# Optimization experiments

Hardware: AMD Instinct MI355X
Metric: run time of the kernel (lower is better)

The kernel has to match this reference:

```python
import jax
import jax.numpy as jnp
from jax import lax
import numpy as np


D_MODEL = 1024
BATCH = 16
SEQ = 2048
DEPTH = 4

GRID_W = 64
CTX_LEN = 256
HEAD_DIM = 64
MIX_WIDTH = D_MODEL
NA_HEADS = 8
NA_WIN_R = 8
NA_WIN_C = 16
NA_QCOLS = 16
NA_KCOLS = NA_QCOLS + NA_WIN_C
MLA_HEADS = 8
MLA_Q_RANK = 384
MLA_KV_RANK = 256
MLA_NOPE = 64
MLA_ROPE = 32
MLA_V = 64
ATTN_BLOCK = 128
SWA_Q_HEADS = 16
SWA_KV_HEADS = 2
SWA_WINDOW = 128
SWA_BLOCK = 128
D_FF = 2816
CONV_W = 3
ROPE_BASE = 10000.0
LN_EPS = 1e-6
RMS_EPS = 1e-6
NEG = -1e30
DEEPNORM_ALPHA = (2 * DEPTH) ** 0.25
DEEPNORM_BETA = (8 * DEPTH) ** -0.25
N_EVEN = (DEPTH + 1) // 2
N_ODD = DEPTH // 2
NA_WIDTH = NA_HEADS * HEAD_DIM
EVEN_SPLITS = [NA_WIDTH, 2 * NA_WIDTH, 3 * NA_WIDTH, 3 * NA_WIDTH + MLA_Q_RANK, 3 * NA_WIDTH + MLA_Q_RANK + MLA_KV_RANK]
EVEN_IN = 3 * NA_WIDTH + MLA_Q_RANK + MLA_KV_RANK + MLA_ROPE
ODD_SPLITS = [SWA_Q_HEADS * HEAD_DIM, (SWA_Q_HEADS + SWA_KV_HEADS) * HEAD_DIM]
ODD_IN = (SWA_Q_HEADS + 2 * SWA_KV_HEADS) * HEAD_DIM


def layer_norm(x):
    xf = x.astype(jnp.float32)
    mu = jnp.mean(xf, axis=-1, keepdims=True)
    var = jnp.mean(jnp.square(xf - mu), axis=-1, keepdims=True)
    return ((xf - mu) * lax.rsqrt(var + LN_EPS)).astype(x.dtype)


def rms_norm(x, g):
    xf = x.astype(jnp.float32)
    y = xf * lax.rsqrt(jnp.mean(jnp.square(xf), axis=-1, keepdims=True) + RMS_EPS)
    return y.astype(x.dtype) * g


def modulate(h, shift, scale):
    return h * (1 + scale) + shift


def axial_rope(n_tokens, rot_dim, dtype):
    axis_dim = rot_dim // 2
    t = jnp.arange(n_tokens)
    row = (t // GRID_W).astype(jnp.float32)[:, None]
    col = (t % GRID_W).astype(jnp.float32)[:, None]
    inv_freq = ROPE_BASE ** (-jnp.arange(0, axis_dim, 2, dtype=jnp.float32) / axis_dim)
    ar, ac = row * inv_freq, col * inv_freq
    ang = jnp.concatenate([ar, ar, ac, ac], axis=-1)
    return jnp.cos(ang).astype(dtype), jnp.sin(ang).astype(dtype)


def _rotate_half(v):
    a, b = jnp.split(v, 2, axis=-1)
    return jnp.concatenate([-b, a], axis=-1)


def apply_rope(x, cos, sin):
    xr, xc = jnp.split(x, 2, axis=-1)
    return x * cos + jnp.concatenate([_rotate_half(xr), _rotate_half(xc)], axis=-1) * sin


def dense_attention(q, k, v):
    B, T, H, dh = q.shape
    s = jnp.einsum('bqhd,bkhd->bhqk', q, k).astype(jnp.float32) * dh ** -0.5
    p = jax.nn.softmax(s, axis=-1).astype(v.dtype)
    return jnp.einsum('bhqk,bkhd->bqhd', p, v).reshape(B, T, H * dh)


def _na_column_tables():
    n_cb = GRID_W // NA_QCOLS
    q_col = np.arange(GRID_W).reshape(n_cb, NA_QCOLS)
    k_start = np.clip(np.arange(n_cb) * NA_QCOLS - NA_WIN_C // 2, 0, GRID_W - NA_KCOLS)
    k_col = k_start[:, None] + np.arange(NA_KCOLS)
    w_start = np.clip(q_col - NA_WIN_C // 2, 0, GRID_W - NA_WIN_C)
    kc = k_col[:, None, :]
    col_ok = (kc >= w_start[..., None]) & (kc < w_start[..., None] + NA_WIN_C)
    dcol_idx = np.clip(kc - q_col[..., None] + NA_WIN_C - 1, 0, 2 * NA_WIN_C - 2)
    return k_col, col_ok, dcol_idx


def neighbourhood_attention(q, k, v, k_ctx, v_ctx, rpb):
    B, S, H, dh = q.shape
    rows = S // GRID_W
    kr = min(NA_WIN_R, rows)
    n_cb = GRID_W // NA_QCOLS
    n_loc = kr * NA_KCOLS
    k_col, col_ok, dcol_idx = _na_column_tables()
    scale = dh ** -0.5
    qg = q.reshape(B, rows, n_cb, NA_QCOLS, H, dh)
    kg = k.reshape(B, rows, GRID_W, H, dh)
    vg = v.reshape(B, rows, GRID_W, H, dh)
    rpb_col = rpb[:, :, dcol_idx]
    mask = col_ok[:, :, None, :]

    def one_row(r):
        r0 = jnp.clip(r - NA_WIN_R // 2, 0, rows - kr)
        q_r = lax.dynamic_index_in_dim(qg, r, axis=1, keepdims=False)
        k_blk = lax.dynamic_slice_in_dim(kg, r0, kr, axis=1)[:, :, k_col]
        v_blk = lax.dynamic_slice_in_dim(vg, r0, kr, axis=1)[:, :, k_col]
        drow_idx = r0 + jnp.arange(kr) - r + NA_WIN_R - 1
        bias = jnp.take(rpb_col, drow_idx, axis=1).transpose(0, 2, 3, 1, 4)
        s_loc = jnp.einsum('bnqhd,bmnkhd->bhnqmk', q_r, k_blk) * scale + bias
        s_loc = jnp.where(mask, s_loc.astype(jnp.float32), NEG).reshape(B, H, n_cb, NA_QCOLS, n_loc)
        s_ctx = jnp.einsum('bnqhd,bchd->bhnqc', q_r, k_ctx).astype(jnp.float32) * scale
        p = jax.nn.softmax(jnp.concatenate([s_loc, s_ctx], axis=-1), axis=-1).astype(v.dtype)
        p_loc = p[..., :n_loc].reshape(B, H, n_cb, NA_QCOLS, kr, NA_KCOLS)
        o = (jnp.einsum('bhnqmk,bmnkhd->bnqhd', p_loc, v_blk)
             + jnp.einsum('bhnqc,bchd->bnqhd', p[..., n_loc:], v_ctx))
        return o.reshape(B, GRID_W, H * dh)

    out = lax.map(one_row, jnp.arange(rows))
    return out.swapaxes(0, 1).reshape(B, S, H * dh)


def mla_attention(qn, qr, kn, kr, v):
    B, T = qn.shape[:2]
    s = jnp.einsum('bqhd,bkhd->bhqk', qn, kn) + jnp.einsum('bqhd,bkd->bhqk', qr, kr)
    p = jax.nn.softmax(s.astype(jnp.float32) * (MLA_NOPE + MLA_ROPE) ** -0.5, axis=-1).astype(v.dtype)
    return jnp.einsum('bhqk,bkhd->bqhd', p, v).reshape(B, T, -1)


def mla_latent(qn, qr, kn, kr, v):
    B, S = qn.shape[:2]
    nb = S // ATTN_BLOCK
    blk = lambda t: t.reshape(B, nb, ATTN_BLOCK, *t.shape[2:]).swapaxes(0, 1)
    out = lax.map(lambda a: mla_attention(a[0], a[1], kn, kr, v), (blk(qn), blk(qr)))
    return out.swapaxes(0, 1).reshape(B, S, -1)


def window_gqa_latent(q, k, v, k_ctx, v_ctx, sink):
    B, S, Hq, dh = q.shape
    Hkv = k.shape[2]
    G = Hq // Hkv
    nb = S // SWA_BLOCK
    span = SWA_BLOCK + 2 * SWA_WINDOW
    scale = dh ** -0.5
    qb = q.reshape(B, nb, SWA_BLOCK, Hkv, G, dh).swapaxes(0, 1)
    pad = ((0, 0), (SWA_WINDOW, SWA_WINDOW), (0, 0), (0, 0))
    kp, vp = jnp.pad(k, pad), jnp.pad(v, pad)
    qi = jnp.arange(SWA_BLOCK)[:, None]
    kk = jnp.arange(span)[None, :]
    band = (kk >= qi) & (kk <= qi + 2 * SWA_WINDOW)
    s_sink = jnp.broadcast_to(sink.astype(jnp.float32).reshape(1, Hkv, G, 1, 1), (B, Hkv, G, SWA_BLOCK, 1))

    def one_block(args):
        n, q_n = args
        start = n * SWA_BLOCK
        k_n = lax.dynamic_slice_in_dim(kp, start, span, axis=1)
        v_n = lax.dynamic_slice_in_dim(vp, start, span, axis=1)
        key_pos = start - SWA_WINDOW + kk
        ok = band & (key_pos >= 0) & (key_pos < S)
        s_loc = jnp.einsum('bqhgd,bkhd->bhgqk', q_n, k_n).astype(jnp.float32) * scale
        s_loc = jnp.where(ok, s_loc, NEG)
        s_ctx = jnp.einsum('bqhgd,bchd->bhgqc', q_n, k_ctx).astype(jnp.float32) * scale
        p = jax.nn.softmax(jnp.concatenate([s_loc, s_ctx, s_sink], axis=-1), axis=-1).astype(v.dtype)
        o = (jnp.einsum('bhgqk,bkhd->bqhgd', p[..., :span], v_n)
             + jnp.einsum('bhgqc,bchd->bqhgd', p[..., span:-1], v_ctx))
        return o.reshape(B, SWA_BLOCK, Hq * dh)

    out = lax.map(one_block, (jnp.arange(nb), qb))
    return out.swapaxes(0, 1).reshape(B, S, Hq * dh)


def gqa_sink_dense(q, k, v, sink):
    B, T, Hq, dh = q.shape
    Hkv = k.shape[2]
    G = Hq // Hkv
    qg = q.reshape(B, T, Hkv, G, dh)
    s = jnp.einsum('bqhgd,bkhd->bhgqk', qg, k).astype(jnp.float32) * dh ** -0.5
    s_sink = jnp.broadcast_to(sink.astype(jnp.float32).reshape(1, Hkv, G, 1, 1), (B, Hkv, G, T, 1))
    p = jax.nn.softmax(jnp.concatenate([s, s_sink], axis=-1), axis=-1)[..., :-1].astype(v.dtype)
    return jnp.einsum('bhgqk,bkhd->bqhgd', p, v).reshape(B, T, Hq * dh)


def conv_ffn(h, w_up, b_up, conv_w, conv_b, w_down, b_down):
    T = h.shape[1]
    u = h @ w_up + b_up
    r = CONV_W // 2
    up = jnp.pad(u, ((0, 0), (r, r), (0, 0)))
    u = sum(up[:, i:i + T] * conv_w[i] for i in range(CONV_W)) + conv_b
    a, g = jnp.split(u, 2, axis=-1)
    return (a * jax.nn.silu(g)) @ w_down + b_down


def even_project(z, q_norm_g, w_uq, kv_norm_g, w_ukv):
    B, T, _ = z.shape
    qa, ka, va, cq, ckv, k_rope = jnp.split(z, EVEN_SPLITS, axis=-1)
    heads = lambda t: t.reshape(B, T, NA_HEADS, HEAD_DIM)
    q = (rms_norm(cq, q_norm_g) @ w_uq).reshape(B, T, MLA_HEADS, MLA_NOPE + MLA_ROPE)
    kv = (rms_norm(ckv, kv_norm_g) @ w_ukv).reshape(B, T, MLA_HEADS, MLA_NOPE + MLA_V)
    return (heads(qa), heads(ka), heads(va), q[..., :MLA_NOPE], q[..., MLA_NOPE:],
            kv[..., :MLA_NOPE], k_rope, kv[..., MLA_NOPE:])


def even_mixer(h, h_ctx, w_in, rpb, q_norm_g, w_uq, kv_norm_g, w_ukv, w_out, rope, with_ctx_out):
    cos, sin = rope
    qa, ka, va, qn, qr, kn, kr, vm = even_project(h @ w_in, q_norm_g, w_uq, kv_norm_g, w_ukv)
    qa_c, ka_c, va_c, qn_c, qr_c, kn_c, kr_c, vm_c = even_project(h_ctx @ w_in, q_norm_g, w_uq, kv_norm_g, w_ukv)
    qr = apply_rope(qr, cos[:, None, :], sin[:, None, :])
    kr = apply_rope(kr, cos, sin)
    o_a = neighbourhood_attention(qa, ka, va, ka_c, va_c, rpb)
    o_b = mla_latent(qn, qr, jnp.concatenate([kn, kn_c], axis=1), jnp.concatenate([kr, kr_c], axis=1),
                     jnp.concatenate([vm, vm_c], axis=1))
    y = jnp.concatenate([o_a, o_b], axis=-1) @ w_out
    if not with_ctx_out:
        return y, None
    o_ac = dense_attention(qa_c, ka_c, va_c)
    o_bc = mla_attention(qn_c, qr_c, kn_c, kr_c, vm_c)
    return y, jnp.concatenate([o_ac, o_bc], axis=-1) @ w_out


def odd_project(z):
    B, T, _ = z.shape
    q, k, v = jnp.split(z, ODD_SPLITS, axis=-1)
    return (q.reshape(B, T, SWA_Q_HEADS, HEAD_DIM), k.reshape(B, T, SWA_KV_HEADS, HEAD_DIM),
            v.reshape(B, T, SWA_KV_HEADS, HEAD_DIM))


def odd_mixer(h, h_ctx, w_in, sink, w_out, rope, with_ctx_out):
    cos, sin = rope
    q, k, v = odd_project(h @ w_in)
    q_c, k_c, v_c = odd_project(h_ctx @ w_in)
    q = apply_rope(q, cos[:, None, :], sin[:, None, :])
    k = apply_rope(k, cos[:, None, :], sin[:, None, :])
    y = window_gqa_latent(q, k, v, k_c, v_c, sink) @ w_out
    if not with_ctx_out:
        return y, None
    return y, gqa_sink_dense(q_c, k_c, v_c, sink) @ w_out
# ... rest of the reference not shown
```

## Files before the change

### kernel.hip

```cpp
#include <hip/hip_runtime.h>
#include <hip/hip_cooperative_groups.h>
#include <cstdint>
#include <cstdio>
namespace cg = cooperative_groups;

#ifndef MK_PER_PHASE_LAUNCH
#define MK_PER_PHASE_LAUNCH 0
#endif

#define LAS __attribute__((address_space(3)))
#define GET_TID() int tid_ = threadIdx.x; asm volatile("" : "+v"(tid_)); const int tid = tid_, lane = tid & 63, wid = __builtin_amdgcn_readfirstlane(tid >> 6); const int gw = blockIdx.x * 8 + wid; (void)gw; (void)lane; (void)tid
#ifdef ONLY
#define EN(x) ((x) == ONLY)
#else
#define EN(x) true
#endif
typedef unsigned short bf16_t;
typedef short bf16x8 __attribute__((ext_vector_type(8)));
typedef short s16x4 __attribute__((ext_vector_type(4)));
typedef float f32x4 __attribute__((ext_vector_type(4)));
typedef float f32x16 __attribute__((ext_vector_type(16)));
typedef unsigned u32x4 __attribute__((ext_vector_type(4)));
typedef unsigned u32x2 __attribute__((ext_vector_type(2)));

// ... 93 lines not shown
    Unit cur, nxt; int ui = 0;
    if (!S.next(0, cur)) return;
    f32x4 acc[2][2][4][2];
#pragma unroll
    for (int a = 0; a < 2; ++a)
#pragma unroll
        for (int b = 0; b < 2; ++b)
#pragma unroll
            for (int m = 0; m < 4; ++m)
#pragma unroll
                for (int n = 0; n < 2; ++n) acc[a][b][m][n] = (f32x4){0.f, 0.f, 0.f, 0.f};
    bf16x8 At[4][2], B0[2][2], B1[2][2];
    const char* cA = (const char*)g.A + (size_t)cur.pm * tstepA; const char* cB = (const char*)g.Bt + (size_t)cur.pn * tstepB;
    PG8_STAGE(PG8_SB(0, 0), cB, voffB); PG8_STAGE(PG8_SB(0, 1), cB + hstepB, voffB); PG8_STAGE(PG8_SA(0, 0), cA, voffA); PG8_STAGE(PG8_SA(0, 1), cA + hstepA, voffA);
    if (wr == 1) PG8_BAR;
    PG8_WAIT_V(2); PG8_BAR;
    PG8_STAGE(PG8_SB(1, 0), cB + kstep, voffB); PG8_STAGE(PG8_SA(1, 0), cA + kstep, voffA); PG8_STAGE(PG8_SB(1, 1), cB + hstepB + kstep, voffB);
    PG8_WAIT_V(6); PG8_BAR;
    for (;;) {
        const bool has_next = S.next(ui + 1, nxt);
        const char* nA = has_next ? (const char*)g.A + (size_t)nxt.pm * tstepA : cA; const char* nB = has_next ? (const char*)g.Bt + (size_t)nxt.pn * tstepB : cB;
        for (int t = 0; t < nt; t += 2) {
            const bool last = (t == nt - 2);
            const char* a1 = cA + (size_t)(t + 1) * kstep;
            const char* a2 = last ? nA : cA + (size_t)(t + 2) * kstep; const char* b2 = last ? nB : cB + (size_t)(t + 2) * kstep;
            const char* a3 = a2 + kstep; const char* b3 = b2 + kstep;
            PG8_LDB(B0, 0, 0); PG8_LDB(B1, 0, 1); PG8_SCHED; PG8_LDA(At, 0, 0); PG8_STAGE(PG8_SA(1, 1), a1 + hstepA, voffA);
            PG8_WAIT_V(8); PG8_WAIT_L(0); PG8_BAR; PG8_MMA(0, 0, At, B0); PG8_MMA(0, 1, At, B1); PG8_BAR; PG8_SCHED;
            PG8_LDA(At, 0, 1); PG8_STAGE(PG8_SB(0, 0), b2, voffB); PG8_STAGE(PG8_SB(0, 1), b2 + hstepB, voffB); PG8_STAGE(PG8_SA(0, 0), a2, voffA);
            PG8_WAIT_V(8); PG8_WAIT_L(0); PG8_BAR; PG8_MMA(1, 0, At, B0); PG8_MMA(1, 1, At, B1); PG8_BAR; PG8_SCHED;
            PG8_LDB(B0, 1, 0); PG8_LDB(B1, 1, 1); PG8_SCHED; PG8_LDA(At, 1, 0); PG8_STAGE(PG8_SA(0, 1), a2 + hstepA, voffA);
            PG8_WAIT_V(8); PG8_WAIT_L(0); PG8_BAR; PG8_MMA(0, 0, At, B0); PG8_MMA(0, 1, At, B1); PG8_BAR; PG8_SCHED;
            PG8_LDA(At, 1, 1); PG8_STAGE(PG8_SB(1, 0), b3, voffB); PG8_STAGE(PG8_SB(1, 1), b3 + hstepB, voffB); PG8_STAGE(PG8_SA(1, 0), a3, voffA);
            PG8_WAIT_V(8); PG8_WAIT_L(0); PG8_BAR; PG8_MMA(1, 0, At, B0); PG8_MMA(1, 1, At, B1); PG8_BAR; PG8_SCHED;
        }
        if (wr == 0) PG8_BAR;
        E(acc, cur, wr, wc, fr, fq);
        if (!has_next) break;
#pragma unroll
        for (int a = 0; a < 2; ++a)
#pragma unroll
            for (int b = 0; b < 2; ++b)
#pragma unroll
                for (int m = 0; m < 4; ++m)
#pragma unroll
                    for (int n = 0; n < 2; ++n) acc[a][b][m][n] = (f32x4){0.f, 0.f, 0.f, 0.f};
// ... 19 lines not shown
__device__ __forceinline__ void rope_apply(f32x4& v0, f32x4& v1, int kind, int row, int wc, int fq, const float* tabM, const float* tabS) {
    const int t = row & 2047, gr = t >> 6, gc = t & 63;
    const float* tb; float sgn; f32x4 p0, p1;
    if (kind == 1) {
        const int pos = (fq < 2) ? gr : gc; tb = tabM + pos * 16; sgn = (fq & 1) ? 1.f : -1.f;
#pragma unroll
        for (int e = 0; e < 4; ++e) { p0[e] = __shfl_xor(v0[e], 16); p1[e] = __shfl_xor(v1[e], 16); }
    } else {
        const int pos = (wc & 1) ? gc : gr; tb = tabS + pos * 32 + (fq & 1) * 16; sgn = (fq & 2) ? 1.f : -1.f;
#pragma unroll
        for (int e = 0; e < 4; ++e) { p0[e] = __shfl_xor(v0[e], 32); p1[e] = __shfl_xor(v1[e], 32); }
    }
    const f32x4 c0 = *(const f32x4*)(tb), c1 = *(const f32x4*)(tb + 4), c2 = *(const f32x4*)(tb + 8), c3 = *(const f32x4*)(tb + 12);
    v0[0] = v0[0] * c0[0] + sgn * p0[0] * c0[1]; v0[1] = v0[1] * c0[2] + sgn * p0[1] * c0[3];
    v0[2] = v0[2] * c1[0] + sgn * p0[2] * c1[1]; v0[3] = v0[3] * c1[2] + sgn * p0[3] * c1[3];
    v1[0] = v1[0] * c2[0] + sgn * p1[0] * c2[1]; v1[1] = v1[1] * c2[2] + sgn * p1[1] * c2[3];
    v1[2] = v1[2] * c3[0] + sgn * p1[2] * c3[1]; v1[3] = v1[3] * c3[2] + sgn * p1[3] * c3[3];
}
__device__ __forceinline__ void store_bf16x8(bf16_t* p, f32x4 v0, f32x4 v1) {
    u32x4 w; w.x = cvt_pk_bf16(v0[0], v0[1]); w.y = cvt_pk_bf16(v0[2], v0[3]); w.z = cvt_pk_bf16(v1[0], v1[1]); w.w = cvt_pk_bf16(v1[2], v1[3]);
    *(u32x4*)p = w;
}

struct EpiZ {
    bf16_t* Z; int ldz; int odd; const float* tabM; const float* tabS; float* ssq;
    __device__ __forceinline__ void operator()(const f32x4 (&acc)[2][2][4][2], const Unit& u, int wr_in, int wc_in, int fr_in, int fq_in) const {
        int fr = fr_in, fq = fq_in, wr = wr_in, wc = wc_in; asm volatile("" : "+v"(fr), "+v"(fq), "+s"(wr), "+s"(wc));
        const bool lat = u.pm < 128;
#pragma unroll
        for (int bj = 0; bj < 2; ++bj) {
            const int g32 = u.pn * 8 + bj * 4 + wc;
            if (!odd && g32 >= 48 && g32 < 68) {
#pragma unroll
                for (int ai = 0; ai < 2; ++ai)
#pragma unroll
                    for (int m = 0; m < 4; ++m) {
                        const f32x4 a = acc[ai][bj][m][0], b = acc[ai][bj][m][1];
                        float ss = (a[0] * a[0] + a[1] * a[1]) + (a[2] * a[2] + a[3] * a[3]) + (b[0] * b[0] + b[1] * b[1]) + (b[2] * b[2] + b[3] * b[3]);
                        ss += __shfl_xor(ss, 16); ss += __shfl_xor(ss, 32);
                        if (fq == 0) ssq[(size_t)(u.pm * 256 + ai * 128 + wr * 64 + 4 * fr + m) * 20 + (g32 - 48)] = ss;
                    }
            }
            int rope = 0; float sc = 1.f;
            if (!odd) { if (g32 < 16) sc = QS64; if (g32 == 68 && lat) rope = 1; }
            else { if (g32 < 32) sc = QS64; if (g32 < 36 && lat) rope = 2; }
            const int col0 = g32 * 32 + 8 * fq;
#pragma unroll
            for (int ai = 0; ai < 2; ++ai)
#pragma unroll
                for (int m = 0; m < 4; ++m) {
                    const int row = u.pm * 256 + ai * 128 + wr * 64 + 4 * fr + m;
                    f32x4 v0 = acc[ai][bj][m][0], v1 = acc[ai][bj][m][1];
                    if (rope) rope_apply(v0, v1, rope, row, wc, fq, tabM, tabS);
                    v0 = v0 * sc; v1 = v1 * sc;
                    store_bf16x8(Z + (size_t)row * ldz + col0, v0, v1);
                }
        }
    }
};
struct EpiQK {
    bf16_t* O; int ldo; const float* ssq; int nslot; float invn; int isq; const float* tabM;
    __device__ __forceinline__ void operator()(const f32x4 (&acc)[2][2][4][2], const Unit& u, int wr_in, int wc_in, int fr_in, int fq_in) const {
        int fr = fr_in, fq = fq_in, wr = wr_in, wc = wc_in; asm volatile("" : "+v"(fr), "+v"(fq), "+s"(wr), "+s"(wc));
        const bool lat = u.pm < 128;
        const float sc = isq ? QS96 : 1.f;
#pragma unroll
        for (int ai = 0; ai < 2; ++ai)
#pragma unroll
            for (int m = 0; m < 4; ++m) {
                const int row = u.pm * 256 + ai * 128 + wr * 64 + 4 * fr + m;
                const float* sp = ssq + (size_t)row * 20;
                const f32x4 p0 = *(const f32x4*)(sp), p1 = *(const f32x4*)(sp + 4);
                float ss = (p0[0] + p0[1]) + (p0[2] + p0[3]) + (p1[0] + p1[1]) + (p1[2] + p1[3]);
                if (nslot == 12) { const f32x4 p2 = *(const f32x4*)(sp + 8); ss += (p2[0] + p2[1]) + (p2[2] + p2[3]); }
                const float rs = sc / sqrtf(ss * invn + RMS_EPS);
#pragma unroll
                for (int bj = 0; bj < 2; ++bj) {
                    const int g32 = u.pn * 8 + bj * 4 + wc;
                    const int rope = (isq && lat && (g32 % 3 == 2)) ? 1 : 0;
                    f32x4 v0 = acc[ai][bj][m][0] * rs, v1 = acc[ai][bj][m][1] * rs;
                    if (rope) rope_apply(v0, v1, 1, row, wc, fq, tabM, tabM);
                    store_bf16x8(O + (size_t)row * ldo + g32 * 32 + 8 * fq, v0, v1);
                }
            }
    }
};
struct EpiRes {
    const float* srcL; const float* srcC; float* dstL; float* dstC; const float* gate; const float* bias; const float* stat;
    __device__ __forceinline__ void operator()(const f32x4 (&acc)[2][2][4][2], const Unit& u, int wr_in, int wc_in, int fr_in, int fq_in) const {
        int fr = fr_in, fq = fq_in, wr = wr_in, wc = wc_in; asm volatile("" : "+v"(fr), "+v"(fq), "+s"(wr), "+s"(wc));
        const bool lat = u.pm < 128;
        const int b = lat ? (u.pm >> 3) : 16;
        const float* gp = gate + (size_t)b * 6144;
        const float* src = lat ? srcL : srcC; float* dst = lat ? dstL : dstC;
        const int rbase = (lat ? u.pm : (u.pm - 128)) * 256 + wr * 64 + 4 * fr;
        const int colw = u.pn * 256 + wc * 32 + 8 * fq;
#pragma unroll
        for (int ai = 0; ai < 2; ++ai) {
            float sa[4], sb[4];
#pragma unroll
            for (int m = 0; m < 4; ++m) { sa[m] = ALPHA; sb[m] = 0.f;
                if (stat) { const float2 st = *(const float2*)(stat + 2 * (size_t)(u.pm * 256 + wr * 64 + 4 * fr + ai * 128 + m)); sa[m] = ALPHA * st.y; sb[m] = -sa[m] * st.x; } }
#pragma unroll
            for (int bj = 0; bj < 2; ++bj) {
                const int col0 = colw + bj * 128;
                f32x4 x[4][2];
#pragma unroll
                for (int m = 0; m < 4; ++m) { const float* p = src + (size_t)(rbase + ai * 128 + m) * DM + col0; x[m][0] = *(const f32x4*)(p); x[m][1] = *(const f32x4*)(p + 4); }
                const f32x4 g0 = *(const f32x4*)(gp + col0), g1 = *(const f32x4*)(gp + col0 + 4);
                f32x4 b0 = (f32x4){0.f, 0.f, 0.f, 0.f}, b1 = b0;
                if (bias) { b0 = *(const f32x4*)(bias + col0); b1 = *(const f32x4*)(bias + col0 + 4); }
#pragma unroll
                for (int m = 0; m < 4; ++m) {
                    float* q = dst + (size_t)(rbase + ai * 128 + m) * DM + col0;
                    const f32x4 r0 = x[m][0] * sa[m] + sb[m] + g0 * (acc[ai][bj][m][0] + b0), r1 = x[m][1] * sa[m] + sb[m] + g1 * (acc[ai][bj][m][1] + b1);
                    *(f32x4*)(q) = r0; *(f32x4*)(q + 4) = r1;
                }
                __builtin_amdgcn_sched_barrier(0);
            }
        }
    }
};
__device__ __forceinline__ float dpp_shr1(float v) { return __builtin_bit_cast(float, __builtin_amdgcn_update_dpp(0, __builtin_bit_cast(int, v), 0x111, 0xf, 0xf, true)); }
__device__ __forceinline__ float dpp_shl1(float v) { return __builtin_bit_cast(float, __builtin_amdgcn_update_dpp(0, __builtin_bit_cast(int, v), 0x101, 0xf, 0xf, true)); }
struct EpiUp {
    bf16_t* G; float* halo; const float* b_up; const float* conv_w; const float* conv_b; LAS float* pl;
    __device__ __forceinline__ void operator()(const f32x4 (&acc)[2][2][4][2], const Unit& u, int wr_in, int wc_in, int fr_in, int fq_in) const {
        typedef float f32x2 __attribute__((ext_vector_type(2)));
        int fr = fr_in, fq = fq_in, wr = wr_in, wc = wc_in; asm volatile("" : "+v"(fr), "+v"(fq), "+s"(wr), "+s"(wc));
        const int lane = fq * 16 + fr;
        const int cw0 = u.pn * 128 + wc * 32;
        const int ca0 = cw0 + 8 * fq;
        const int tcol0 = u.pn * 256 + wc * 32 + 8 * fq;
        LAS float* P = pl + (wr * 4 + wc) * 320;
        {
#pragma unroll
            for (int k = 0; k < 5; ++k) { const int idx = lane + 64 * k, p = idx >> 5, c = idx & 31; const int col = cw0 + c + (p >= 5 ? FFH : 0); const int pp = p >= 5 ? p - 5 : p;
                const float v = (pp == 0) ? b_up[col] : (pp == 4) ? conv_b[col] : conv_w[(size_t)(pp - 1) * FF2 + col];
                P[idx] = v; }
        }
#pragma unroll
        for (int ai = 0; ai < 2; ++ai) {
            if (fr == 0 || fr == 15) {
                const int g64 = u.pm * 4 + ai * 2 + wr;
                float* hp = halo + ((size_t)(g64 * 4 + (fr ? 2 : 0))) * FF2 + tcol0;
#pragma unroll
                for (int n = 0; n < 2; ++n) {
                    const f32x4 bua = *(const LAS f32x4*)(P + 8 * fq + 4 * n), bug = *(const LAS f32x4*)(P + 160 + 8 * fq + 4 * n);
                    const f32x4 a0 = fr ? acc[ai][0][2][n] : acc[ai][0][0][n], a1 = fr ? acc[ai][0][3][n] : acc[ai][0][1][n];
                    const f32x4 g0 = fr ? acc[ai][1][2][n] : acc[ai][1][0][n], g1 = fr ? acc[ai][1][3][n] : acc[ai][1][1][n];
                    *(f32x4*)(hp + 4 * n) = a0 + bua; *(f32x4*)(hp + 128 + 4 * n) = g0 + bug;
                    *(f32x4*)(hp + FF2 + 4 * n) = a1 + bua; *(f32x4*)(hp + FF2 + 128 + 4 * n) = g1 + bug;
                }
            }
            u32x4 pk[4];
#pragma unroll
            for (int n = 0; n < 2; ++n)
#pragma unroll
                for (int ep = 0; ep < 2; ++ep) {
                    const int e0 = 2 * ep; const LAS float* pc = P + 8 * fq + 4 * n + e0;
                    const f32x2 bua = *(const LAS f32x2*)(pc), w0a = *(const LAS f32x2*)(pc + 32), w1a = *(const LAS f32x2*)(pc + 64), w2a = *(const LAS f32x2*)(pc + 96), cba = *(const LAS f32x2*)(pc + 128);
                    const f32x2 bug = *(const LAS f32x2*)(pc + 160), w0g = *(const LAS f32x2*)(pc + 192), w1g = *(const LAS f32x2*)(pc + 224), w2g = *(const LAS f32x2*)(pc + 256), cbg = *(const LAS f32x2*)(pc + 288);
                    f32x2 av[4];
// ... 28 lines not shown
            bf16_t* gp = G + (size_t)(u.pm * 256 + ai * 128 + wr * 64 + 4 * fr) * FFH + ca0;
            if (fr != 0) *(u32x4*)(gp) = pk[0];
            *(u32x4*)(gp + FFH) = pk[1];
            *(u32x4*)(gp + 2 * FFH) = pk[2];
            if (fr != 15) *(u32x4*)(gp + 3 * FFH) = pk[3];
        }
    }
};

struct AttnDesc {
    const bf16_t* q; int ldq;
    bf16_t* o; int ldo;
    const bf16_t* k; int ldk;
    const bf16_t* kr; int ldkr;
    const bf16_t* v; int ldv;
    int nloc, loc_row0, ctx_row0;
    int mode;
    int a0, a1, a2;
    float sink;
};
constexpr int ATT_KBUF = 64 * 208, ATT_VOFF = 2 * ATT_KBUF, ATT_RPB = ATT_VOFF + 2 * 8192;
constexpr int ATT2_KSTG = 2 * ATT_KBUF, ATT2_VOFF = 2 * ATT2_KSTG, ATT2_VSTG = 2 * 8192;

__device__ __forceinline__ void attn_unit_mla(LAS unsigned char* lds, const AttnDesc& A, int tid, int wid, int lane) {
    constexpr int KSTR = (96 + 8) * 2, NS = 6;
    const int r32 = lane & 31, h = lane >> 5;
    const int nt = A.nloc + 4, nstg = nt >> 1;
    bf16x8 qf[NS];
#pragma unroll
    for (int s = 0; s < NS; ++s) qf[s] = *(const bf16x8*)(A.q + (size_t)r32 * A.ldq + 16 * s + 8 * h);
    f32x16 o0, o1;
#pragma unroll
    for (int r = 0; r < 16; ++r) { o0[r] = 0.f; o1[r] = 0.f; }
    float mrun = -1e30f, lrun = 0.f;
    const int skey = tid >> 3, sch = tid & 7;
    u32x4 ka, va, kra = (u32x4){0u, 0u, 0u, 0u}, kb_, vb_, krb = (u32x4){0u, 0u, 0u, 0u};
#define MLA_LOAD(KR, VR, KRR, tt) do { const int t1_ = (tt); const int row0_ = (t1_ < A.nloc) ? A.loc_row0 + 64 * t1_ : A.ctx_row0 + 64 * (t1_ - A.nloc); \
        KR = *(const u32x4*)(A.k + (size_t)(row0_ + skey) * A.ldk + 8 * sch); VR = *(const u32x4*)(A.v + (size_t)(row0_ + skey) * A.ldv + 8 * sch); \
        if (tid < 256) KRR = *(const u32x4*)(A.kr + (size_t)(row0_ + (tid >> 2)) * A.ldkr + 8 * (tid & 3)); } while (0)
#define MLA_STORE(KR, VR, KRR, kbp, vbp) do { *(LAS u32x4*)((kbp) + skey * KSTR + sch * 16) = KR; \
        if (tid < 256) *(LAS u32x4*)((kbp) + (tid >> 2) * KSTR + 128 + (tid & 3) * 16) = KRR; \
        *(LAS u32x4*)((vbp) + (sch >> 2) * 4096 + skey * 64 + (sch & 3) * 16) = VR; } while (0)
    MLA_LOAD(ka, va, kra, 0); MLA_LOAD(kb_, vb_, krb, 1);
    const int vtr_off = ((lane & 15) >> 2) * 64 + (16 * ((lane >> 4) & 1) + 4 * (lane & 3)) * 2 + 4 * h * 64;
    for (int st = 0; st < nstg; ++st) {
        LAS unsigned char* kbuf = lds + (st & 1) * ATT2_KSTG;
        LAS unsigned char* vbuf = lds + ATT2_VOFF + (st & 1) * ATT2_VSTG;
        MLA_STORE(ka, va, kra, kbuf, vbuf); MLA_STORE(kb_, vb_, krb, kbuf + ATT_KBUF, vbuf + 8192);
        __syncthreads();
        if (st + 1 < nstg) { MLA_LOAD(ka, va, kra, 2 * st + 2); MLA_LOAD(kb_, vb_, krb, 2 * st + 3); }
        f32x16 s0, s1, s2, s3;
#pragma unroll
        for (int r = 0; r < 16; ++r) { s0[r] = 0.f; s1[r] = 0.f; s2[r] = 0.f; s3[r] = 0.f; }
#pragma unroll
        for (int s = 0; s < NS; ++s) {
            const int co = (16 * s + 8 * h) * 2;
            const bf16x8 k0 = *(const LAS bf16x8*)(kbuf + r32 * KSTR + co);
            const bf16x8 k1 = *(const LAS bf16x8*)(kbuf + (32 + r32) * KSTR + co);
            const bf16x8 k2 = *(const LAS bf16x8*)(kbuf + ATT_KBUF + r32 * KSTR + co);
            const bf16x8 k3 = *(const LAS bf16x8*)(kbuf + ATT_KBUF + (32 + r32) * KSTR + co);
            s0 = __builtin_amdgcn_mfma_f32_32x32x16_bf16(k0, qf[s], s0, 0, 0, 0);
            s1 = __builtin_amdgcn_mfma_f32_32x32x16_bf16(k1, qf[s], s1, 0, 0, 0);
            s2 = __builtin_amdgcn_mfma_f32_32x32x16_bf16(k2, qf[s], s2, 0, 0, 0);
            s3 = __builtin_amdgcn_mfma_f32_32x32x16_bf16(k3, qf[s], s3, 0, 0, 0);
        }
        float m0 = fmaxf(fmaxf(s0[0], s1[0]), fmaxf(s2[0], s3[0]));
#pragma unroll
        for (int r = 1; r < 16; ++r) { m0 = fmaxf(fmaxf(m0, s0[r]), s1[r]); m0 = fmaxf(fmaxf(m0, s2[r]), s3[r]); }
        float mx = fmaxf(m0, __shfl_xor(m0, 32));
        if (__builtin_amdgcn_ballot_w64(mx > mrun + 8.0f) != 0ull) {
            const float mnew = fmaxf(mrun, mx);
            const float alpha = __builtin_amdgcn_exp2f(mrun - mnew);
            mrun = mnew; lrun *= alpha;
#pragma unroll
            for (int r = 0; r < 16; ++r) { o0[r] *= alpha; o1[r] *= alpha; }
        }
        float ra = 0.f, rb = 0.f;
#pragma unroll
        for (int r = 0; r < 16; ++r) { s0[r] = __builtin_amdgcn_exp2f(s0[r] - mrun); s1[r] = __builtin_amdgcn_exp2f(s1[r] - mrun); s2[r] = __builtin_amdgcn_exp2f(s2[r] - mrun); s3[r] = __builtin_amdgcn_exp2f(s3[r] - mrun);
            ra += s0[r] + s1[r]; rb += s2[r] + s3[r]; }
        lrun += ra + rb;
#define MLA_PACK(S, q) __builtin_bit_cast(bf16x8, (u32x4){cvt_pk_bf16_m(S[8 * (q) + 0], S[8 * (q) + 1]), cvt_pk_bf16_m(S[8 * (q) + 2], S[8 * (q) + 3]), cvt_pk_bf16_m(S[8 * (q) + 4], S[8 * (q) + 5]), cvt_pk_bf16_m(S[8 * (q) + 6], S[8 * (q) + 7])})
#define MLA_PV(PF, vbp, ks) do { const LAS unsigned char* vp = (vbp) + vtr_off + (ks) * 16 * 64; \
            const s16x4 a0 = __builtin_bit_cast(s16x4, __builtin_amdgcn_ds_read_tr16_b64_v4i16((LAS s16x4*)(vp))); \
            const s16x4 a1 = __builtin_bit_cast(s16x4, __builtin_amdgcn_ds_read_tr16_b64_v4i16((LAS s16x4*)(vp + 8 * 64))); \
            const s16x4 c0 = __builtin_bit_cast(s16x4, __builtin_amdgcn_ds_read_tr16_b64_v4i16((LAS s16x4*)(vp + 4096))); \
            const s16x4 c1 = __builtin_bit_cast(s16x4, __builtin_amdgcn_ds_read_tr16_b64_v4i16((LAS s16x4*)(vp + 4096 + 8 * 64))); \
            const bf16x8 va_ = (bf16x8){a0[0], a0[1], a0[2], a0[3], a1[0], a1[1], a1[2], a1[3]}; \
            const bf16x8 vc_ = (bf16x8){c0[0], c0[1], c0[2], c0[3], c1[0], c1[1], c1[2], c1[3]}; \
            o0 = __builtin_amdgcn_mfma_f32_32x32x16_bf16(va_, PF, o0, 0, 0, 0); o1 = __builtin_amdgcn_mfma_f32_32x32x16_bf16(vc_, PF, o1, 0, 0, 0); } while (0)
        { const bf16x8 p = MLA_PACK(s0, 0); MLA_PV(p, vbuf, 0); }
        { const bf16x8 p = MLA_PACK(s0, 1); MLA_PV(p, vbuf, 1); }
        { const bf16x8 p = MLA_PACK(s1, 0); MLA_PV(p, vbuf, 2); }
        { const bf16x8 p = MLA_PACK(s1, 1); MLA_PV(p, vbuf, 3); }
        { const bf16x8 p = MLA_PACK(s2, 0); MLA_PV(p, vbuf + 8192, 0); }
        { const bf16x8 p = MLA_PACK(s2, 1); MLA_PV(p, vbuf + 8192, 1); }
        { const bf16x8 p = MLA_PACK(s3, 0); MLA_PV(p, vbuf + 8192, 2); }
        { const bf16x8 p = MLA_PACK(s3, 1); MLA_PV(p, vbuf + 8192, 3); }
    }
#undef MLA_LOAD
#undef MLA_STORE
#undef MLA_PACK
#undef MLA_PV
    const float ltot = lrun + __shfl_xor(lrun, 32);
    const float inv = 1.0f / ltot;
    bf16_t* op = A.o + (size_t)r32 * A.ldo + 4 * h;
#pragma unroll
    for (int g4 = 0; g4 < 4; ++g4) {
        u32x2 w;
        w.x = cvt_pk_bf16_m(o0[4 * g4 + 0] * inv, o0[4 * g4 + 1] * inv); w.y = cvt_pk_bf16_m(o0[4 * g4 + 2] * inv, o0[4 * g4 + 3] * inv);
        *(u32x2*)(op + 8 * g4) = w;
        w.x = cvt_pk_bf16_m(o1[4 * g4 + 0] * inv, o1[4 * g4 + 1] * inv); w.y = cvt_pk_bf16_m(o1[4 * g4 + 2] * inv, o1[4 * g4 + 3] * inv);
        *(u32x2*)(op + 32 + 8 * g4) = w;
    }
    __syncthreads();
}

template <int DQ>
__device__ __forceinline__ void attn_unit(LAS unsigned char* lds, const AttnDesc& A, int tid, int wid, int lane) {
    constexpr int KSTR = (DQ + 8) * 2, NS = DQ / 16;
    const int r32 = lane & 31, h = lane >> 5;
    const int nt = A.nloc + 4;
    bf16x8 qf[NS];
#pragma unroll
    for (int s = 0; s < NS; ++s) qf[s] = *(const bf16x8*)(A.q + (size_t)r32 * A.ldq + 16 * s + 8 * h);
    f32x16 o0, o1;
#pragma unroll
    for (int r = 0; r < 16; ++r) { o0[r] = 0.f; o1[r] = 0.f; }
    float mrun = -1e30f, lrun = 0.f;
    f32x16 zero16;
#pragma unroll
    for (int r = 0; r < 16; ++r) zero16[r] = 0.f;
    asm volatile("" : "+v"(zero16));
    const int skey = tid >> 3, sch = tid & 7;
    u32x4 kreg, vreg, krreg = (u32x4){0u, 0u, 0u, 0u};
    {
        const int row0 = (0 < A.nloc) ? A.loc_row0 : A.ctx_row0;
        kreg = *(const u32x4*)(A.k + (size_t)(row0 + skey) * A.ldk + 8 * sch);
        vreg = *(const u32x4*)(A.v + (size_t)(row0 + skey) * A.ldv + 8 * sch);
        if (DQ == 96 && tid < 256) krreg = *(const u32x4*)(A.kr + (size_t)(row0 + (tid >> 2)) * A.ldkr + 8 * (tid & 3));
    }
    const LAS float* rpbl = (const LAS float*)(lds + ATT_RPB);
    const int vtr_off = ((lane & 15) >> 2) * 64 + (16 * ((lane >> 4) & 1) + 4 * (lane & 3)) * 2 + 4 * h * 64;
// ... 288 lines not shown
                    const f32x4 hv = v * (sc + 1.0f) + sh;
                    u32x2 w; w.x = cvt_pk_bf16(hv[0], hv[1]); w.y = cvt_pk_bf16(hv[2], hv[3]);
                    *(u32x2*)(HO + (size_t)row * DM + col) = w; }
            }
        } else {
            const int li = l >> 1; const bool even = !(l & 1); const bool with_ctx = l < 3;
            const float* modl = MODS + (size_t)l * 17 * 6144;
            const int Mrows = with_ctx ? MT : ML;
            if (kind == 0 && EN(0)) {
                pg8::Gemm g{HO, WB + w_win(l), MT, even ? ZE : ZO, DM, DM}; pg8::StaticOrder S; S.init(MT, g.N, G, (int)blockIdx.x);
                EpiZ E{Z, even ? ZE : ZO, even ? 0 : 1, tabM, tabS, SSQ};
                pg8::gemm_phase<EpiZ>(lds, g, S, E);
            } else if (kind == 1 && EN(1)) {
                for (int which = 0; which < 2; ++which) {
                    pg8::Gemm g; EpiQK E;
                    if (which == 0) { g = pg8::Gemm{Z + 1536, WB + w_uq(l), MT, 768, 384, ZE}; E = EpiQK{Q2, 768, SSQ, 12, 1.0f / 384.0f, 1, tabM}; }
                    else { g = pg8::Gemm{Z + 1920, WB + w_ukv(l), MT, 1024, 256, ZE}; E = EpiQK{KV2, 1024, SSQ + 12, 8, 1.0f / 256.0f, 0, tabM}; }
                    pg8::StaticOrder S; S.init(MT, g.N, G, (int)blockIdx.x);
                    pg8::gemm_phase<EpiQK>(lds, g, S, E);
                }
            } else if (kind == 2 && EN(2)) {
                GET_TID();
                const int nunits = with_ctx ? 2304 : 2048;
                if (wid >= 4) __builtin_amdgcn_s_setprio(3);
                LAS float* rpbl = (LAS float*)(lds + ATT_RPB);
                const int vblk = (G % 8 == 0) ? (int)(blockIdx.x % 8) * (G / 8) + (int)(blockIdx.x / 8) : (int)blockIdx.x;
                for (int ui = vblk; ui < nunits; ui += G) {
                    AttnDesc A; bool dq96 = false;
                    A.sink = -1e30f; A.mode = 0; A.a0 = 0; A.a1 = 0; A.a2 = 0; A.kr = Z; A.ldkr = 0; A.nloc = 0; A.loc_row0 = 0;
                    if (even) {
                        if (ui < 1024 || (ui >= 2048 && ui < 2176)) {
                            dq96 = true; int b, hh, qrow;
                            if (ui < 1024) { b = ui >> 6; hh = (ui >> 3) & 7; qrow = b * 2048 + 256 * (ui & 7); A.nloc = 32; A.loc_row0 = b * 2048; }
                            else { const int j = ui - 2048; b = j >> 3; hh = j & 7; qrow = ML + b * 256; }
                            qrow += 32 * wid; A.ctx_row0 = ML + b * 256;
                            A.q = Q2 + (size_t)qrow * 768 + 96 * hh; A.ldq = 768;
                            A.o = HO + (size_t)qrow * DM + 512 + 64 * hh; A.ldo = DM;
                            A.k = KV2 + 128 * hh; A.ldk = 1024; A.kr = Z + 2176; A.ldkr = ZE; A.v = KV2 + 128 * hh + 64; A.ldv = 1024;
                        } else {
                            int b, hh, qrow;
                            if (ui < 2048) { const int j = ui - 1024; b = j >> 6; hh = (j >> 3) & 7; const int R4 = j & 7; qrow = b * 2048 + 256 * R4;
                                const int lo = min(max(4 * R4 - 4, 0), 24), hi = min(max(4 * R4 - 1, 0), 24) + 8;
                                A.nloc = hi - lo; A.loc_row0 = b * 2048 + 64 * lo; A.mode = 1; A.a0 = lo; A.a1 = 4 * R4 + (wid >> 1); A.a2 = min(max(A.a1 - 4, 0), 24);
                                for (int x = tid; x < 465; x += 512) rpbl[x] = args.in[IN_RPB][(size_t)(li * 8 + hh) * 465 + x] * LOG2E;
                            } else { const int j = ui - 2176; b = j >> 3; hh = j & 7; qrow = ML + b * 256; }
                            qrow += 32 * wid; A.ctx_row0 = ML + b * 256;
                            A.q = Z + (size_t)qrow * ZE + 64 * hh; A.ldq = ZE; A.o = HO + (size_t)qrow * DM + 64 * hh; A.ldo = DM;
                            A.k = Z + 512 + 64 * hh; A.ldk = ZE; A.v = Z + 1024 + 64 * hh; A.ldv = ZE;
                        }
                    } else {
                        int b, qh, kvh, qrow;
                        if (ui < 2048) { b = ui >> 7; kvh = (ui >> 6) & 1; const int tb = ui & 63; const int q0 = 32 * tb; qh = 8 * kvh + wid; qrow = b * 2048 + q0;
                            const int ks64 = ((q0 - 128) >> 6) << 6;
                            const int tlo = ks64 < 0 ? (-ks64) >> 6 : 0; int thi = (2048 - ks64) >> 6; if (thi > 5) thi = 5;
                            A.nloc = thi - tlo; const int pos0 = ks64 + 64 * tlo; A.loc_row0 = b * 2048 + pos0; A.mode = 2; A.a0 = pos0; A.a1 = q0;
                        } else { const int j = ui - 2048; b = j >> 4; qh = j & 15; kvh = qh >> 3; qrow = ML + b * 256 + 32 * wid; }
                        A.ctx_row0 = ML + b * 256;
                        A.sink = args.in[IN_SINKS][li * 16 + qh] * LOG2E;
                        A.q = Z + (size_t)qrow * ZO + 64 * qh; A.ldq = ZO; A.o = HO + (size_t)qrow * DM + 64 * qh; A.ldo = DM;
                        A.k = Z + 1024 + 64 * kvh; A.ldk = ZO; A.v = Z + 1152 + 64 * kvh; A.ldv = ZO;
                    }
                    if (dq96) attn_unit_mla(lds, A, tid, wid, lane); else attn_unit<64>(lds, A, tid, wid, lane);
                }
                __builtin_amdgcn_s_setprio(0);
            } else if ((kind == 3 || kind == 7 || ((kind == 4 || kind == 8) && with_ctx && (blockIdx.x & 3) == 0)) && EN(3)) {
                const bool ctxpart = (kind == 4 || kind == 8);
                const bool isout = (kind == 3 || kind == 4);
                pg8::Gemm g; EpiRes E;
                const float* sL = (l == 0 && isout) ? args.in[IN_X] : XL; const float* sC = (l == 0 && isout) ? args.in[IN_CTX] : XC;
                if (isout) { g = pg8::Gemm{HO, WB + w_wout(l), MT, DM, DM, DM}; E = EpiRes{sL, sC, XL, XC, modl + 2048, nullptr, (l == 0) ? nullptr : STAT}; }
                else { g = pg8::Gemm{GB, WB + w_down(l), MT, DM, FFH, FFH}; E = EpiRes{sL, sC, XL, XC, modl + 5120, args.in[IN_BDOWN] + l * 1024, STAT}; }
                pg8::StaticOrder S;
                if (ctxpart) S.init(MC, DM, G / 4, (int)(blockIdx.x >> 2), ML / 256); else S.init(ML, DM, G, (int)blockIdx.x);
                pg8::gemm_phase<EpiRes>(lds, g, S, E);
            } else if ((kind == 4 || kind == 8 || kind == 9 || kind == 10) && EN(4)) {
                GET_TID();
                const bool first = (kind == 4 || kind == 9);
                const bool lastln = (l == 3 && kind == 8);
                const float* mp0 = first ? modl + 3072 : (lastln ? modl : modl + 17 * 6144);
                int rbeg = 0, rend = ML, wstart = gw, wstride = NGW;
                if (kind == 9 || kind == 10) { rbeg = ML; rend = MT; }
                else if (with_ctx) { const int bi = (int)blockIdx.x - (int)(blockIdx.x >> 2) - 1; wstart = bi * 8 + wid; wstride = (G - G / 4) * 8; }
                auto ln_row = [&](const int row, f32x4 (&v)[4]) __attribute__((always_inline)) {
                    const bool lat = row < ML;
                    float* xr = lat ? XL + (size_t)row * DM : XC + (size_t)(row - ML) * DM;
                    const float* mp = mp0 + (size_t)(lat ? (row >> 11) : 16) * 6144;
                    float s = 0.f;
// ... 114 lines not shown
```

Measured before the change: 5.968 ms.

## Prefetch up-proj epilogue params via async LDS loads and software-pipeline MLA attention LDS reads

The up-projection GEMM epilogue now loads its bias and conv parameters into LDS with global_load_lds early in the K loop, so the epilogue no longer waits on scalar global loads. The MLA attention unit double-buffers K fragment reads and V transposed reads so each LDS read is issued one step ahead of the MFMA that uses it, guided by sched_group_barrier and s_setprio hints. The per-wave priority boost for upper waves in the attention phase is removed. Risks include higher register pressure from the extra fragment buffers and a possible race on the prefetched LDS region if the epilogue reads it before the async copy completes.

```diff
diff --git a/kernel.hip b/kernel.hip
--- a/kernel.hip
+++ b/kernel.hip
@@ -139,6 +139,7 @@
         const char* nA = has_next ? (const char*)g.A + (size_t)nxt.pm * tstepA : cA; const char* nB = has_next ? (const char*)g.Bt + (size_t)nxt.pn * tstepB : cB;
         for (int t = 0; t < nt; t += 2) {
             const bool last = (t == nt - 2);
+            if constexpr (Epi::PREFETCH) { if (t == 2) E.prefetch(cur, wr, wc, lane); }
             const char* a1 = cA + (size_t)(t + 1) * kstep;
             const char* a2 = last ? nA : cA + (size_t)(t + 2) * kstep; const char* b2 = last ? nB : cB + (size_t)(t + 2) * kstep;
             const char* a3 = a2 + kstep; const char* b3 = b2 + kstep;
@@ -204,7 +205,7 @@
     *(u32x4*)p = w;
 }
 
-struct EpiZ {
+struct EpiZ { static constexpr bool PREFETCH = false;
     bf16_t* Z; int ldz; int odd; const float* tabM; const float* tabS; float* ssq;
     __device__ __forceinline__ void operator()(const f32x4 (&acc)[2][2][4][2], const Unit& u, int wr_in, int wc_in, int fr_in, int fq_in) const {
         int fr = fr_in, fq = fq_in, wr = wr_in, wc = wc_in; asm volatile("" : "+v"(fr), "+v"(fq), "+s"(wr), "+s"(wc));
@@ -240,7 +241,7 @@
         }
     }
 };
-struct EpiQK {
+struct EpiQK { static constexpr bool PREFETCH = false;
     bf16_t* O; int ldo; const float* ssq; int nslot; float invn; int isq; const float* tabM;
     __device__ __forceinline__ void operator()(const f32x4 (&acc)[2][2][4][2], const Unit& u, int wr_in, int wc_in, int fr_in, int fq_in) const {
         int fr = fr_in, fq = fq_in, wr = wr_in, wc = wc_in; asm volatile("" : "+v"(fr), "+v"(fq), "+s"(wr), "+s"(wc));
@@ -267,7 +268,7 @@
             }
     }
 };
-struct EpiRes {
+struct EpiRes { static constexpr bool PREFETCH = false;
     const float* srcL; const float* srcC; float* dstL; float* dstC; const float* gate; const float* bias; const float* stat;
     __device__ __forceinline__ void operator()(const f32x4 (&acc)[2][2][4][2], const Unit& u, int wr_in, int wc_in, int fr_in, int fq_in) const {
         int fr = fr_in, fq = fq_in, wr = wr_in, wc = wc_in; asm volatile("" : "+v"(fr), "+v"(fq), "+s"(wr), "+s"(wc));
@@ -305,8 +306,17 @@
 };
 __device__ __forceinline__ float dpp_shr1(float v) { return __builtin_bit_cast(float, __builtin_amdgcn_update_dpp(0, __builtin_bit_cast(int, v), 0x111, 0xf, 0xf, true)); }
 __device__ __forceinline__ float dpp_shl1(float v) { return __builtin_bit_cast(float, __builtin_amdgcn_update_dpp(0, __builtin_bit_cast(int, v), 0x101, 0xf, 0xf, true)); }
-struct EpiUp {
+struct EpiUp { static constexpr bool PREFETCH = true;
     bf16_t* G; float* halo; const float* b_up; const float* conv_w; const float* conv_b; LAS float* pl;
+    __device__ __forceinline__ void prefetch(const Unit& u, int wr, int wc, int lane_in) const {
+        int lane = lane_in; asm volatile("" : "+v"(lane));
+        const int cw0 = u.pn * 128 + wc * 32;
+        LAS float* P = pl + (wr * 4 + wc) * 320;
+#pragma unroll
+        for (int k = 0; k < 5; ++k) { const int idx = lane + 64 * k, p = idx >> 5, c = idx & 31; const int col = cw0 + c + (p >= 5 ? FFH : 0); const int pp = p >= 5 ? p - 5 : p;
+            const float* src = (pp == 0) ? b_up + col : (pp == 4) ? conv_b + col : conv_w + (size_t)(pp - 1) * FF2 + col;
+            __builtin_amdgcn_global_load_lds((const unsigned*)src, (LAS unsigned*)(P + 64 * k), 4, 0, 0); }
+    }
     __device__ __forceinline__ void operator()(const f32x4 (&acc)[2][2][4][2], const Unit& u, int wr_in, int wc_in, int fr_in, int fq_in) const {
         typedef float f32x2 __attribute__((ext_vector_type(2)));
         int fr = fr_in, fq = fq_in, wr = wr_in, wc = wc_in; asm volatile("" : "+v"(fr), "+v"(fq), "+s"(wr), "+s"(wc));
@@ -315,12 +325,7 @@
         const int ca0 = cw0 + 8 * fq;
         const int tcol0 = u.pn * 256 + wc * 32 + 8 * fq;
         LAS float* P = pl + (wr * 4 + wc) * 320;
-        {
-#pragma unroll
-            for (int k = 0; k < 5; ++k) { const int idx = lane + 64 * k, p = idx >> 5, c = idx & 31; const int col = cw0 + c + (p >= 5 ? FFH : 0); const int pp = p >= 5 ? p - 5 : p;
-                const float v = (pp == 0) ? b_up[col] : (pp == 4) ? conv_b[col] : conv_w[(size_t)(pp - 1) * FF2 + col];
-                P[idx] = v; }
-        }
+        (void)lane;
 #pragma unroll
         for (int ai = 0; ai < 2; ++ai) {
             if (fr == 0 || fr == 15) {
@@ -395,8 +400,10 @@
 constexpr int ATT_KBUF = 64 * 208, ATT_VOFF = 2 * ATT_KBUF, ATT_RPB = ATT_VOFF + 2 * 8192;
 constexpr int ATT2_KSTG = 2 * ATT_KBUF, ATT2_VOFF = 2 * ATT2_KSTG, ATT2_VSTG = 2 * 8192;
 
-__device__ __forceinline__ void attn_unit_mla(LAS unsigned char* lds, const AttnDesc& A, int tid, int wid, int lane) {
+__device__ __forceinline__ void attn_unit_mla(LAS unsigned char* lds, const AttnDesc& A, int tid_in, int wid, int lane_in) {
     constexpr int KSTR = (96 + 8) * 2, NS = 6;
+    int tid = tid_in; asm volatile("" : "+v"(tid));
+    const int lane = tid & 63; (void)lane_in;
     const int r32 = lane & 31, h = lane >> 5;
     const int nt = A.nloc + 4, nstg = nt >> 1;
     bf16x8 qf[NS];
@@ -416,6 +423,12 @@
         *(LAS u32x4*)((vbp) + (sch >> 2) * 4096 + skey * 64 + (sch & 3) * 16) = VR; } while (0)
     MLA_LOAD(ka, va, kra, 0); MLA_LOAD(kb_, vb_, krb, 1);
     const int vtr_off = ((lane & 15) >> 2) * 64 + (16 * ((lane >> 4) & 1) + 4 * (lane & 3)) * 2 + 4 * h * 64;
+#define MLA_VRD0(VA, VC, vbp) do { const LAS unsigned char* vp = (vbp) + vtr_off; \
+            const s16x4 a0 = __builtin_bit_cast(s16x4, __builtin_amdgcn_ds_read_tr16_b64_v4i16((LAS s16x4*)(vp))); \
+            const s16x4 a1 = __builtin_bit_cast(s16x4, __builtin_amdgcn_ds_read_tr16_b64_v4i16((LAS s16x4*)(vp + 8 * 64))); \
+            const s16x4 c0 = __builtin_bit_cast(s16x4, __builtin_amdgcn_ds_read_tr16_b64_v4i16((LAS s16x4*)(vp + 4096))); \
+            const s16x4 c1 = __builtin_bit_cast(s16x4, __builtin_amdgcn_ds_read_tr16_b64_v4i16((LAS s16x4*)(vp + 4096 + 8 * 64))); \
+            VA = (bf16x8){a0[0], a0[1], a0[2], a0[3], a1[0], a1[1], a1[2], a1[3]}; VC = (bf16x8){c0[0], c0[1], c0[2], c0[3], c1[0], c1[1], c1[2], c1[3]}; } while (0)
     for (int st = 0; st < nstg; ++st) {
         LAS unsigned char* kbuf = lds + (st & 1) * ATT2_KSTG;
         LAS unsigned char* vbuf = lds + ATT2_VOFF + (st & 1) * ATT2_VSTG;
@@ -425,18 +438,26 @@
         f32x16 s0, s1, s2, s3;
 #pragma unroll
         for (int r = 0; r < 16; ++r) { s0[r] = 0.f; s1[r] = 0.f; s2[r] = 0.f; s3[r] = 0.f; }
+        __builtin_amdgcn_s_setprio(1);
+        bf16x8 kf[2][4];
+#define MLA_KRD(SET, st_) do { const int co_ = (16 * (st_) + 8 * h) * 2; \
+            kf[SET][0] = *(const LAS bf16x8*)(kbuf + r32 * KSTR + co_); kf[SET][1] = *(const LAS bf16x8*)(kbuf + (32 + r32) * KSTR + co_); \
+            kf[SET][2] = *(const LAS bf16x8*)(kbuf + ATT_KBUF + r32 * KSTR + co_); kf[SET][3] = *(const LAS bf16x8*)(kbuf + ATT_KBUF + (32 + r32) * KSTR + co_); } while (0)
+        MLA_KRD(0, 0);
+        __builtin_amdgcn_sched_group_barrier(0x100, 4, 0);
 #pragma unroll
         for (int s = 0; s < NS; ++s) {
-            const int co = (16 * s + 8 * h) * 2;
-            const bf16x8 k0 = *(const LAS bf16x8*)(kbuf + r32 * KSTR + co);
-            const bf16x8 k1 = *(const LAS bf16x8*)(kbuf + (32 + r32) * KSTR + co);
-            const bf16x8 k2 = *(const LAS bf16x8*)(kbuf + ATT_KBUF + r32 * KSTR + co);
-            const bf16x8 k3 = *(const LAS bf16x8*)(kbuf + ATT_KBUF + (32 + r32) * KSTR + co);
-            s0 = __builtin_amdgcn_mfma_f32_32x32x16_bf16(k0, qf[s], s0, 0, 0, 0);
-            s1 = __builtin_amdgcn_mfma_f32_32x32x16_bf16(k1, qf[s], s1, 0, 0, 0);
-            s2 = __builtin_amdgcn_mfma_f32_32x32x16_bf16(k2, qf[s], s2, 0, 0, 0);
-            s3 = __builtin_amdgcn_mfma_f32_32x32x16_bf16(k3, qf[s], s3, 0, 0, 0);
-        }
+            if (s + 1 < NS) { MLA_KRD((s + 1) & 1, s + 1); __builtin_amdgcn_sched_group_barrier(0x100, 4, 0); }
+            s0 = __builtin_amdgcn_mfma_f32_32x32x16_bf16(kf[s & 1][0], qf[s], s0, 0, 0, 0);
+            s1 = __builtin_amdgcn_mfma_f32_32x32x16_bf16(kf[s & 1][1], qf[s], s1, 0, 0, 0);
+            s2 = __builtin_amdgcn_mfma_f32_32x32x16_bf16(kf[s & 1][2], qf[s], s2, 0, 0, 0);
+            s3 = __builtin_amdgcn_mfma_f32_32x32x16_bf16(kf[s & 1][3], qf[s], s3, 0, 0, 0);
+            __builtin_amdgcn_sched_group_barrier(0x008, 4, 0);
+        }
+#undef MLA_KRD
+        __builtin_amdgcn_s_setprio(0);
+        bf16x8 va0, vc0;
+        MLA_VRD0(va0, vc0, vbuf);
         float m0 = fmaxf(fmaxf(s0[0], s1[0]), fmaxf(s2[0], s3[0]));
 #pragma unroll
         for (int r = 1; r < 16; ++r) { m0 = fmaxf(fmaxf(m0, s0[r]), s1[r]); m0 = fmaxf(fmaxf(m0, s2[r]), s3[r]); }
@@ -462,18 +483,31 @@
             const bf16x8 va_ = (bf16x8){a0[0], a0[1], a0[2], a0[3], a1[0], a1[1], a1[2], a1[3]}; \
             const bf16x8 vc_ = (bf16x8){c0[0], c0[1], c0[2], c0[3], c1[0], c1[1], c1[2], c1[3]}; \
             o0 = __builtin_amdgcn_mfma_f32_32x32x16_bf16(va_, PF, o0, 0, 0, 0); o1 = __builtin_amdgcn_mfma_f32_32x32x16_bf16(vc_, PF, o1, 0, 0, 0); } while (0)
-        { const bf16x8 p = MLA_PACK(s0, 0); MLA_PV(p, vbuf, 0); }
-        { const bf16x8 p = MLA_PACK(s0, 1); MLA_PV(p, vbuf, 1); }
-        { const bf16x8 p = MLA_PACK(s1, 0); MLA_PV(p, vbuf, 2); }
-        { const bf16x8 p = MLA_PACK(s1, 1); MLA_PV(p, vbuf, 3); }
-        { const bf16x8 p = MLA_PACK(s2, 0); MLA_PV(p, vbuf + 8192, 0); }
-        { const bf16x8 p = MLA_PACK(s2, 1); MLA_PV(p, vbuf + 8192, 1); }
-        { const bf16x8 p = MLA_PACK(s3, 0); MLA_PV(p, vbuf + 8192, 2); }
-        { const bf16x8 p = MLA_PACK(s3, 1); MLA_PV(p, vbuf + 8192, 3); }
+        __builtin_amdgcn_s_setprio(1);
+#define MLA_VRD(VA, VC, vbp, ks) do { const LAS unsigned char* vp = (vbp) + vtr_off + (ks) * 16 * 64; \
+            const s16x4 a0 = __builtin_bit_cast(s16x4, __builtin_amdgcn_ds_read_tr16_b64_v4i16((LAS s16x4*)(vp))); \
+            const s16x4 a1 = __builtin_bit_cast(s16x4, __builtin_amdgcn_ds_read_tr16_b64_v4i16((LAS s16x4*)(vp + 8 * 64))); \
+            const s16x4 c0 = __builtin_bit_cast(s16x4, __builtin_amdgcn_ds_read_tr16_b64_v4i16((LAS s16x4*)(vp + 4096))); \
+            const s16x4 c1 = __builtin_bit_cast(s16x4, __builtin_amdgcn_ds_read_tr16_b64_v4i16((LAS s16x4*)(vp + 4096 + 8 * 64))); \
+            VA = (bf16x8){a0[0], a0[1], a0[2], a0[3], a1[0], a1[1], a1[2], a1[3]}; VC = (bf16x8){c0[0], c0[1], c0[2], c0[3], c1[0], c1[1], c1[2], c1[3]}; } while (0)
+#define MLA_MM(PF, VA, VC) do { o0 = __builtin_amdgcn_mfma_f32_32x32x16_bf16(VA, PF, o0, 0, 0, 0); o1 = __builtin_amdgcn_mfma_f32_32x32x16_bf16(VC, PF, o1, 0, 0, 0); } while (0)
+        { bf16x8 va1, vc1;
+          { const bf16x8 p = MLA_PACK(s0, 0); MLA_VRD(va1, vc1, vbuf, 1); MLA_MM(p, va0, vc0); }
+          { const bf16x8 p = MLA_PACK(s0, 1); MLA_VRD(va0, vc0, vbuf, 2); MLA_MM(p, va1, vc1); }
+          { const bf16x8 p = MLA_PACK(s1, 0); MLA_VRD(va1, vc1, vbuf, 3); MLA_MM(p, va0, vc0); }
+          { const bf16x8 p = MLA_PACK(s1, 1); MLA_VRD(va0, vc0, vbuf + 8192, 0); MLA_MM(p, va1, vc1); }
+          { const bf16x8 p = MLA_PACK(s2, 0); MLA_VRD(va1, vc1, vbuf + 8192, 1); MLA_MM(p, va0, vc0); }
+          { const bf16x8 p = MLA_PACK(s2, 1); MLA_VRD(va0, vc0, vbuf + 8192, 2); MLA_MM(p, va1, vc1); }
+          { const bf16x8 p = MLA_PACK(s3, 0); MLA_VRD(va1, vc1, vbuf + 8192, 3); MLA_MM(p, va0, vc0); }
+          { const bf16x8 p = MLA_PACK(s3, 1); MLA_MM(p, va1, vc1); } }
+        __builtin_amdgcn_s_setprio(0);
     }
 #undef MLA_LOAD
 #undef MLA_STORE
 #undef MLA_PACK
+#undef MLA_VRD
+#undef MLA_VRD0
+#undef MLA_MM
 #undef MLA_PV
     const float ltot = lrun + __shfl_xor(lrun, 32);
     const float inv = 1.0f / ltot;
@@ -490,8 +524,10 @@
 }
 
 template <int DQ>
-__device__ __forceinline__ void attn_unit(LAS unsigned char* lds, const AttnDesc& A, int tid, int wid, int lane) {
+__device__ __forceinline__ void attn_unit(LAS unsigned char* lds, const AttnDesc& A, int tid_in, int wid, int lane_in) {
     constexpr int KSTR = (DQ + 8) * 2, NS = DQ / 16;
+    int tid = tid_in; asm volatile("" : "+v"(tid));
+    const int lane = tid & 63; (void)lane_in;
     const int r32 = lane & 31, h = lane >> 5;
     const int nt = A.nloc + 4;
     bf16x8 qf[NS];
@@ -826,7 +862,6 @@
             } else if (kind == 2 && EN(2)) {
                 GET_TID();
                 const int nunits = with_ctx ? 2304 : 2048;
-                if (wid >= 4) __builtin_amdgcn_s_setprio(3);
                 LAS float* rpbl = (LAS float*)(lds + ATT_RPB);
                 const int vblk = (G % 8 == 0) ? (int)(blockIdx.x % 8) * (G / 8) + (int)(blockIdx.x / 8) : (int)blockIdx.x;
                 for (int ui = vblk; ui < nunits; ui += G) {
@@ -866,7 +901,6 @@
                     }
                     if (dq96) attn_unit_mla(lds, A, tid, wid, lane); else attn_unit<64>(lds, A, tid, wid, lane);
                 }
-                __builtin_amdgcn_s_setprio(0);
             } else if ((kind == 3 || kind == 7 || ((kind == 4 || kind == 8) && with_ctx && (blockIdx.x & 3) == 0)) && EN(3)) {
                 const bool ctxpart = (kind == 4 || kind == 8);
                 const bool isout = (kind == 3 || kind == 4);
```

Result: no change. 5.869 ms (-1.7%).
